# Performance work log

Measured on AMD Instinct MI355X. Metric: run time of the kernel, lower is better.

Reference implementation:

```python
import jax, jax.numpy as jnp
from jax import lax
import numpy as np

D_MODEL = 2048
BATCH = 1
SEQ = 16384
DEPTH = 2

D_FF = 5632
NORM_EPS = 1e-6
NEG = -1e30

A_HEADS = 4
A_DQK = 128
A_DV = 256
A_WIDTH = A_HEADS * A_DV
A_CHUNK = 64

B_HEADS = 8
B_Q_LORA = 384
B_KV_LORA = 256
B_NOPE = 128
B_ROPE = 64
B_DV = 128
B_QBLOCK = 128
ROPE_BASE = 10000.0

C_WIDTH = 1024
C_BLOCKS = 8
C_BLOCK_DIM = C_WIDTH // C_BLOCKS
C_CONV = 4
C_POW = 8.0

N_BRANCH = 3
BR_WIDTH = 1024

IN_SPLITS = (A_HEADS * A_DQK, A_HEADS * A_DQK, A_WIDTH, A_HEADS, A_HEADS, A_WIDTH,
             B_Q_LORA, B_KV_LORA, B_ROPE,
             C_WIDTH,
             N_BRANCH * D_MODEL)
N_IN = sum(IN_SPLITS)


def rmsnorm(x, g):
    xf = x.astype(jnp.float32)
    y = xf * lax.rsqrt(jnp.mean(xf * xf, axis=-1, keepdims=True) + NORM_EPS)
    return (y * g.astype(jnp.float32)).astype(x.dtype)


def swiglu(x, w_gate, w_up, w_down):
    return (jax.nn.silu(x @ w_gate) * (x @ w_up)) @ w_down


def apply_rope(x, cos, sin):
    xf = x.astype(jnp.float32)
    x1, x2 = jnp.split(xf, 2, axis=-1)
    return jnp.concatenate([x1 * cos - x2 * sin, x1 * sin + x2 * cos], axis=-1).astype(x.dtype)


def _to_chunks(t):
    b, s, h = t.shape[:3]
    t = t.reshape((b, s // A_CHUNK, A_CHUNK, h) + t.shape[3:])
    perm = (1, 0, 3, 2) + tuple(range(4, t.ndim))
    return t.transpose(perm)


def mlstm_chunkwise(q, k, v, i_pre, f_pre):
    b, s, h, _ = q.shape
    qf = q.astype(jnp.float32) * (A_DQK ** -0.5)
    kf = k.astype(jnp.float32)
    vf = v.astype(jnp.float32)
    log_i = i_pre.astype(jnp.float32)
    log_f = jax.nn.log_sigmoid(f_pre.astype(jnp.float32))
    xs = (_to_chunks(qf), _to_chunks(kf), _to_chunks(vf), _to_chunks(log_i), _to_chunks(log_f))
    causal = jnp.tril(jnp.ones((A_CHUNK, A_CHUNK), dtype=bool))

    def step(carry, inp):
        c_prev, n_prev, m_prev = carry
        qc, kc, vc, ic, lfc = inp
        bcum = jnp.cumsum(lfc, axis=-1)
        b_tot = bcum[..., -1]
        d_intra = bcum[..., :, None] - bcum[..., None, :] + ic[..., None, :]
        d_intra = jnp.where(causal, d_intra, NEG)
        d_inter = bcum + m_prev[..., None]
        m_t = jnp.maximum(jnp.max(d_intra, axis=-1), d_inter)
        w_intra = jnp.exp(d_intra - m_t[..., None])
        w_inter = jnp.exp(d_inter - m_t)
        sc = jnp.einsum('bhtd,bhsd->bhts', qc, kc) * w_intra
        num = (jnp.einsum('bhts,bhsv->bhtv', sc, vc)
               + w_inter[..., None] * jnp.einsum('bhtd,bhdv->bhtv', qc, c_prev))
        den = jnp.sum(sc, axis=-1) + w_inter * jnp.einsum('bhtd,bhd->bht', qc, n_prev)
        h_out = num / jnp.maximum(jnp.abs(den), jnp.exp(-m_t))[..., None]
        d_state = b_tot[..., None] - bcum + ic
        m_new = jnp.maximum(b_tot + m_prev, jnp.max(d_state, axis=-1))
        w_state = jnp.exp(d_state - m_new[..., None])
        w_prev = jnp.exp(b_tot + m_prev - m_new)
        c_new = w_prev[..., None, None] * c_prev + jnp.einsum('bhs,bhsd,bhsv->bhdv', w_state, kc, vc)
        n_new = w_prev[..., None] * n_prev + jnp.einsum('bhs,bhsd->bhd', w_state, kc)
        return (c_new, n_new, m_new), h_out

    init = (jnp.zeros((b, h, A_DQK, A_DV), jnp.float32),
            jnp.zeros((b, h, A_DQK), jnp.float32),
            jnp.full((b, h), NEG, jnp.float32))
    _, hs = lax.scan(step, init, xs)
    return hs.transpose(1, 0, 3, 2, 4).reshape(b, s, h, A_DV)


def mla_attention(q, k, v):
    b, s, h, dk = q.shape
    nb = s // B_QBLOCK
    scale = (B_NOPE + B_ROPE) ** -0.5
    qb = q.reshape(b, nb, B_QBLOCK, h, dk).transpose(1, 0, 2, 3, 4)
    kpos = jnp.arange(s)

    def block(args):
        qblk, start = args
        sc = jnp.einsum('bqhd,bkhd->bhqk', qblk, k).astype(jnp.float32) * scale
        qpos = start + jnp.arange(B_QBLOCK)
        sc = jnp.where(kpos[None, :] <= qpos[:, None], sc, NEG)
        p = jax.nn.softmax(sc, axis=-1)
        return jnp.einsum('bhqk,bkhd->bqhd', p.astype(v.dtype), v)

    out = lax.map(block, (qb, jnp.arange(nb) * B_QBLOCK))
    return out.transpose(1, 0, 2, 3, 4).reshape(b, s, h * B_DV)


def causal_depthwise_conv(x, w, bias):
    y = lax.conv_general_dilated(x, w[:, None, :].astype(x.dtype), window_strides=(1,),
                                 padding=[(C_CONV - 1, 0)],
                                 dimension_numbers=('NWC', 'WIO', 'NWC'),
                                 feature_group_count=x.shape[-1])
    return y + bias


def rg_lru(x, w_a, b_a, w_x, b_x, lam):
    b, s, c = x.shape
    xb = x.reshape(b, s, C_BLOCKS, C_BLOCK_DIM)
    r = jax.nn.sigmoid(jnp.einsum('bsnd,nde->bsne', xb, w_a).reshape(b, s, c) + b_a).astype(jnp.float32)
    gi = jax.nn.sigmoid(jnp.einsum('bsnd,nde->bsne', xb, w_x).reshape(b, s, c) + b_x).astype(jnp.float32)
    log_a = -C_POW * r * jax.nn.softplus(-lam.astype(jnp.float32))
    a = jnp.exp(log_a)
    u = jnp.sqrt(-jnp.expm1(2.0 * log_a)) * (gi * x.astype(jnp.float32))

    def combine(left, right):
        a1, b1 = left
        a2, b2 = right
        return a1 * a2, a2 * b1 + b2

    _, h = lax.associative_scan(combine, (a, u), axis=1)
    return h.astype(x.dtype)


def hybrid_layer(x, cos, sin, ffn1_norm, ffn1_w_gate, ffn1_w_up, ffn1_w_down, mix_norm, w_in,
                 mlstm_gate_bias, mlstm_out_norm, mla_q_norm, mla_w_uq, mla_kv_norm, mla_w_ukv,
                 lru_conv_w, lru_conv_b, lru_w_a, lru_b_a, lru_w_x, lru_b_x, lru_lambda,
                 w_branch, w_out, ffn2_norm, ffn2_w_gate, ffn2_w_up, ffn2_w_down):
    b, s, _ = x.shape
    x = x + 0.5 * swiglu(rmsnorm(x, ffn1_norm), ffn1_w_gate, ffn1_w_up, ffn1_w_down)

    u = rmsnorm(x, mix_norm)
    proj = u @ w_in
    offsets = np.cumsum(IN_SPLITS)[:-1].tolist()
    (a_q, a_k, a_v, a_i, a_f, a_o, b_cq, b_ckv, b_kr, c_x, gates) = jnp.split(proj, offsets, axis=-1)

    h_a = mlstm_chunkwise(a_q.reshape(b, s, A_HEADS, A_DQK), a_k.reshape(b, s, A_HEADS, A_DQK),
                          a_v.reshape(b, s, A_HEADS, A_DV),
                          a_i + mlstm_gate_bias[:A_HEADS], a_f + mlstm_gate_bias[A_HEADS:])
    h_a = rmsnorm(h_a, mlstm_out_norm.reshape(A_HEADS, A_DV)).reshape(b, s, A_WIDTH)
    y_a = (jax.nn.sigmoid(a_o.astype(jnp.float32)) * h_a).astype(x.dtype)

    q = (rmsnorm(b_cq, mla_q_norm) @ mla_w_uq).reshape(b, s, B_HEADS, B_NOPE + B_ROPE)
    q_nope, q_rope = jnp.split(q, [B_NOPE], axis=-1)
    q_rope = apply_rope(q_rope, cos[None, :, None, :], sin[None, :, None, :])
    kv = (rmsnorm(b_ckv, mla_kv_norm) @ mla_w_ukv).reshape(b, s, B_HEADS, B_NOPE + B_DV)
    k_nope, v_b = jnp.split(kv, [B_NOPE], axis=-1)
    k_rope = apply_rope(b_kr, cos[None], sin[None])
    k_b = jnp.concatenate([k_nope, jnp.broadcast_to(k_rope[:, :, None, :], (b, s, B_HEADS, B_ROPE))], axis=-1)
    q_b = jnp.concatenate([q_nope, q_rope], axis=-1)
    y_b = mla_attention(q_b, k_b, v_b)

    xc = causal_depthwise_conv(c_x, lru_conv_w, lru_conv_b)
    y_c = rg_lru(xc, lru_w_a, lru_b_a, lru_w_x, lru_b_x, lru_lambda)

    branches = jnp.stack([y_a, y_b, y_c], axis=2)
    proj_b = jnp.einsum('bsjc,jcd->bsjd', branches, w_branch)
    g = jax.nn.sigmoid(gates.reshape(b, s, N_BRANCH, D_MODEL))
    z = jnp.sum(g * proj_b, axis=2)
    x = x + z @ w_out

    x = x + 0.5 * swiglu(rmsnorm(x, ffn2_norm), ffn2_w_gate, ffn2_w_up, ffn2_w_down)
    return x


def setup_inputs(seed: int = 0) -> dict:
    key = jax.random.key(seed)
    ks = jax.random.split(key, 32)
    f32 = jnp.float32
    L = DEPTH

    def nrm(k, shape, fan_in):
        return jax.random.normal(k, shape, f32) * (fan_in ** -0.5)

    def gain(k, shape):
        return 1.0 + 0.01 * jax.random.normal(k, shape, f32)

    f_bias = jnp.linspace(3.0, 6.0, A_HEADS, dtype=f32)[None, :] + 0.01 * jax.random.normal(ks[7], (L, A_HEADS), f32)
    i_bias = 0.1 * jax.random.normal(ks[8], (L, A_HEADS), f32)
    a8 = jax.random.uniform(ks[20], (L, C_WIDTH), f32, 0.9, 0.999)
    a_base = a8 ** (1.0 / C_POW)
    lam = jnp.log(a_base) - jnp.log1p(-a_base)
    return {
        "x": jax.random.normal(ks[0], (BATCH, SEQ, D_MODEL), f32),
        "ffn1_norm": gain(ks[1], (L, D_MODEL)),
        "ffn1_w_gate": nrm(ks[2], (L, D_MODEL, D_FF), D_MODEL),
        "ffn1_w_up": nrm(ks[3], (L, D_MODEL, D_FF), D_MODEL),
        "ffn1_w_down": nrm(ks[4], (L, D_FF, D_MODEL), D_FF),
        "mix_norm": gain(ks[5], (L, D_MODEL)),
        "w_in": nrm(ks[6], (L, D_MODEL, N_IN), D_MODEL),
        "mlstm_gate_bias": jnp.concatenate([i_bias, f_bias], axis=-1),
        "mlstm_out_norm": gain(ks[9], (L, A_WIDTH)),
        "mla_q_norm": gain(ks[10], (L, B_Q_LORA)),
        "mla_w_uq": nrm(ks[11], (L, B_Q_LORA, B_HEADS * (B_NOPE + B_ROPE)), B_Q_LORA),
        "mla_kv_norm": gain(ks[12], (L, B_KV_LORA)),
        "mla_w_ukv": nrm(ks[13], (L, B_KV_LORA, B_HEADS * (B_NOPE + B_DV)), B_KV_LORA),
        "lru_conv_w": nrm(ks[14], (L, C_CONV, C_WIDTH), C_CONV),
        "lru_conv_b": 0.01 * jax.random.normal(ks[15], (L, C_WIDTH), f32),
        "lru_w_a": nrm(ks[16], (L, C_BLOCKS, C_BLOCK_DIM, C_BLOCK_DIM), C_BLOCK_DIM),
        "lru_b_a": 0.01 * jax.random.normal(ks[17], (L, C_WIDTH), f32),
        "lru_w_x": nrm(ks[18], (L, C_BLOCKS, C_BLOCK_DIM, C_BLOCK_DIM), C_BLOCK_DIM),
        "lru_b_x": 0.01 * jax.random.normal(ks[19], (L, C_WIDTH), f32),
        "lru_lambda": lam,
        "w_branch": nrm(ks[21], (L, N_BRANCH, BR_WIDTH, D_MODEL), BR_WIDTH),
        "w_out": nrm(ks[22], (L, D_MODEL, D_MODEL), D_MODEL),
        "ffn2_norm": gain(ks[23], (L, D_MODEL)),
        "ffn2_w_gate": nrm(ks[24], (L, D_MODEL, D_FF), D_MODEL),
        "ffn2_w_up": nrm(ks[25], (L, D_MODEL, D_FF), D_MODEL),
        "ffn2_w_down": nrm(ks[26], (L, D_FF, D_MODEL), D_FF),
        "final_norm": gain(ks[27], (D_MODEL,)),
    }


def reference(x, ffn1_norm, ffn1_w_gate, ffn1_w_up, ffn1_w_down, mix_norm, w_in,
              mlstm_gate_bias, mlstm_out_norm, mla_q_norm, mla_w_uq, mla_kv_norm, mla_w_ukv,
              lru_conv_w, lru_conv_b, lru_w_a, lru_b_a, lru_w_x, lru_b_x, lru_lambda,
              w_branch, w_out, ffn2_norm, ffn2_w_gate, ffn2_w_up, ffn2_w_down, final_norm):
    s = x.shape[1]
    pos = jnp.arange(s, dtype=jnp.float32)
    inv_freq = jnp.power(ROPE_BASE, -jnp.arange(0, B_ROPE, 2, dtype=jnp.float32) / B_ROPE)
    ang = pos[:, None] * inv_freq[None, :]
    cos, sin = jnp.cos(ang), jnp.sin(ang)
    for l in range(DEPTH):
        x = hybrid_layer(x, cos, sin, ffn1_norm[l], ffn1_w_gate[l], ffn1_w_up[l], ffn1_w_down[l],
                         mix_norm[l], w_in[l], mlstm_gate_bias[l], mlstm_out_norm[l],
                         mla_q_norm[l], mla_w_uq[l], mla_kv_norm[l], mla_w_ukv[l],
                         lru_conv_w[l], lru_conv_b[l], lru_w_a[l], lru_b_a[l], lru_w_x[l], lru_b_x[l],
# ... rest of the reference not shown
```

## Files before the change

### kernel.hip

```cpp
#include <hip/hip_runtime.h>
#include <hip/hip_cooperative_groups.h>
#include <cstdio>
#include <cstdint>
namespace cg = cooperative_groups;

#define DI __device__ __forceinline__
#define LAS __attribute__((address_space(3)))
typedef unsigned short bf16_t;
typedef short bf16x8 __attribute__((ext_vector_type(8)));
typedef short s16x4 __attribute__((ext_vector_type(4)));
typedef float f32x2 __attribute__((ext_vector_type(2)));
typedef float f32x4 __attribute__((ext_vector_type(4)));
typedef float f32x16 __attribute__((ext_vector_type(16)));
typedef unsigned u32x2 __attribute__((ext_vector_type(2)));
typedef unsigned u32x4 __attribute__((ext_vector_type(4)));
typedef __bf16 bf16x2_t __attribute__((ext_vector_type(2)));

constexpr int S = 16384, DM = 2048, FF = 5632, NIN = 10952, NP = 11008;
constexpr float EPS = 1e-6f;
constexpr int PC_Q = 0, PC_K = 512, PC_V = 1024, PC_O = 2048, PC_CQ = 3072, PC_CKV = 3456, PC_KR = 3712, PC_CX = 3776, PC_G = 4800, PC_I = 10944, PC_F = 10948;
constexpr float MQS = 0.08838834764831845f;
constexpr float AQS = 0.07216878364870322f * 1.4426950408889634f;

constexpr size_t MiB = 1u << 20;
// ... 476 lines not shown
            for (int g = 0; g < 4; ++g) { u32x2 w; w.x = pk2(acc[d][4 * g], acc[d][4 * g + 1]); w.y = pk2(acc[d][4 * g + 2], acc[d][4 * g + 3]); *(u32x2*)(cs + 32 * d + 8 * g + 4 * h) = w; }
        if (tid < 128) { float s = 0.f;
#pragma unroll 8
            for (int t = 0; t < 64; ++t) s += bf2f(*(LAS const bf16_t*)(Ks + t * 320 + tid * 2));
            SMALL[SM_DN + uid * 128 + tid] = s; }
        __syncthreads();
    }
}
DI void mlstm_b(LAS unsigned char* smem, bf16_t* CS, float* SMALL) {
    const int tid = opaque_tid();
    LAS float* dec = (LAS float*)smem; LAS float* inj = dec + 1024;
    LAS float* sbt = inj + 1024; LAS float* smc = sbt + 1024;
    sbt[tid] = SMALL[SM_BT + tid]; sbt[tid + 512] = SMALL[SM_BT + tid + 512]; smc[tid] = SMALL[SM_MC + tid]; smc[tid + 512] = SMALL[SM_MC + tid + 512];
    __syncthreads();
    if (tid < 4) { float m = -1e30f;
        for (int c = 0; c < 256; ++c) { const float bt = sbt[c * 4 + tid], M = smc[c * 4 + tid]; sbt[c * 4 + tid] = m;
            const float mn = fmaxf(bt + m, M); dec[tid * 256 + c] = __expf(bt + m - mn); inj[tid * 256 + c] = __expf(M - mn); m = mn; } }
    __syncthreads();
    if (blockIdx.x == 0) { SMALL[SM_MPREV + tid] = sbt[tid]; SMALL[SM_MPREV + tid + 512] = sbt[tid + 512]; }
    for (int e = blockIdx.x * 512 + tid; e < 131072; e += gridDim.x * 512) {
        const int hh = e >> 15, idx = e & 32767; bf16_t* pp = CS + (size_t)hh * 32768 + idx; float st = 0.f;
        bf16_t d[32];
#pragma unroll
        for (int i = 0; i < 32; ++i) d[i] = pp[(size_t)i * 131072];
#pragma unroll 1
        for (int c0 = 0; c0 < 256; c0 += 32) {
            bf16_t dn[32];
            const int cn = c0 + 32 < 256 ? c0 + 32 : c0;
#pragma unroll
            for (int i = 0; i < 32; ++i) dn[i] = pp[(size_t)(cn + i) * 131072];
            asm volatile("" ::: "memory");
#pragma unroll
            for (int i = 0; i < 32; ++i) { pp[(size_t)(c0 + i) * 131072] = f2bf(st); st = dec[hh * 256 + c0 + i] * st + inj[hh * 256 + c0 + i] * bf2f(d[i]); }
            asm volatile("" ::: "memory");
#pragma unroll
            for (int i = 0; i < 32; ++i) d[i] = dn[i];
        }
    }
    if (blockIdx.x == gridDim.x - 1) { const int hh = tid >> 7; float* pp = SMALL + SM_DN + tid; float st = 0.f;
#pragma unroll 1
        for (int c0 = 0; c0 < 256; c0 += 32) {
            float d[32];
#pragma unroll
            for (int i = 0; i < 32; ++i) d[i] = pp[(c0 + i) * 512];
            asm volatile("" ::: "memory");
#pragma unroll
            for (int i = 0; i < 32; ++i) { pp[(c0 + i) * 512] = st; st = dec[hh * 256 + c0 + i] * st + inj[hh * 256 + c0 + i] * d[i]; }
            asm volatile("" ::: "memory");
        } }
    __syncthreads();
}
DI void mlstm_c(LAS unsigned char* smem, const bf16_t* P, const float* gbias, const float* onorm, const bf16_t* CS, const float* SMALL, bf16_t* Y) {
    const int tid = opaque_tid(), lane = tid & 63, wid = tid >> 6, l31 = lane & 31, h = lane >> 5, q4 = (lane & 15) >> 2, p4 = lane & 3, blk = (lane >> 4) & 1;
    LAS float* sbc = (LAS float*)smem; LAS float* sav = sbc + 64; LAS float* snp = sbc + 128; LAS float* sx = sbc + 256;
    LAS unsigned char* Qs = smem + 2048;
    LAS unsigned char* Ks = Qs + 17408;
    LAS unsigned char* Vs = Ks + 17408;
    const int tb = wid & 1, dvq = wid >> 1, t = 32 * tb + l31, pr = pi32(l31);
    for (int uid = blockIdx.x; uid < 1024; uid += gridDim.x) {
        const int c = uid >> 2, hh = uid & 3; const size_t row0 = (size_t)c * 64;
        if (wid == 0) {
            const bf16_t* r = P + (row0 + lane) * NP;
            const float li = bf2f(r[PC_I + hh]) + gbias[hh], lf = logsigmoid_(bf2f(r[PC_F + hh]) + gbias[4 + hh]);
            const float bc = wave_incl_scan(lf, lane);
            sbc[lane] = bc; sav[lane] = li - bc;
        }
        if (tid >= 64 && tid < 192) snp[tid - 64] = SMALL[SM_DN + uid * 128 + tid - 64];
#pragma unroll
        for (int i = 0; i < 2; ++i) { const int id = tid + 512 * i, s = id >> 4, d8 = (id & 15) * 8;
            *(LAS u32x4*)(Qs + s * 272 + d8 * 2) = *(const u32x4*)(P + (row0 + s) * NP + PC_Q + hh * 128 + d8);
            *(LAS u32x4*)(Ks + s * 272 + d8 * 2) = *(const u32x4*)(P + (row0 + s) * NP + PC_K + hh * 128 + d8); }
#pragma unroll
        for (int i = 0; i < 4; ++i) { const int id = tid + 512 * i, s = id >> 5, d8 = (id & 31) * 8; *(LAS u32x4*)(Vs + s * 576 + d8 * 2) = *(const u32x4*)(P + (row0 + s) * NP + PC_V + hh * 256 + d8); }
        __syncthreads();
        const float mprev = SMALL[SM_MPREV + uid];
        bf16x8 qf[8];
#pragma unroll
        for (int ks = 0; ks < 8; ++ks) qf[ks] = *(const LAS bf16x8*)(Qs + t * 272 + (16 * ks + 8 * h) * 2);
        f32x16 st0, st1;
#pragma unroll
        for (int i = 0; i < 16; ++i) { st0[i] = 0.f; st1[i] = 0.f; }
#pragma unroll
        for (int ks = 0; ks < 8; ++ks) { const bf16x8 a0 = *(const LAS bf16x8*)(Ks + pr * 272 + (16 * ks + 8 * h) * 2); st0 = mfma32(a0, qf[ks], st0);
            if (tb) { const bf16x8 a1 = *(const LAS bf16x8*)(Ks + (32 + pr) * 272 + (16 * ks + 8 * h) * 2); st1 = mfma32(a1, qf[ks], st1); } }
        const float bt = sbc[t];
        float mx = -1e30f;
#pragma unroll
        for (int i = 0; i < 16; ++i) { const int s = 16 * (i >> 3) + 8 * h + (i & 7); if (s <= t) mx = fmaxf(mx, sav[s]); if (tb) mx = fmaxf(mx, (s + 32 <= t) ? sav[s + 32] : -1e30f); }
        mx = fmaxf(mx, __shfl_xor(mx, 32));
        const float mt = bt + fmaxf(mprev, mx);
        float den = 0.f;
#pragma unroll
        for (int i = 0; i < 16; ++i) { const int s = 16 * (i >> 3) + 8 * h + (i & 7);
            const float w0 = (s <= t) ? expf(bt + sav[s] - mt) * MQS : 0.f; st0[i] *= w0; den += st0[i];
            const float w1 = (tb && (s + 32 <= t)) ? expf(bt + sav[s + 32] - mt) * MQS : 0.f; st1[i] *= w1; den += st1[i]; }
        den += __shfl_xor(den, 32);
        float qn = 0.f;
#pragma unroll
        for (int ks = 0; ks < 8; ++ks)
#pragma unroll
            for (int j = 0; j < 8; ++j) qn += bf2f((bf16_t)qf[ks][j]) * snp[16 * ks + 8 * h + j];
        qn += __shfl_xor(qn, 32);
        const float wi = expf(bt + mprev - mt) * MQS;
        den += wi * qn;
        const float dinv = 1.f / fmaxf(fabsf(den), expf(-mt));
        bf16x8 pf[4];
        pf[0] = pack8(st0[0], st0[1], st0[2], st0[3], st0[4], st0[5], st0[6], st0[7]); pf[1] = pack8(st0[8], st0[9], st0[10], st0[11], st0[12], st0[13], st0[14], st0[15]);
        pf[2] = pack8(st1[0], st1[1], st1[2], st1[3], st1[4], st1[5], st1[6], st1[7]); pf[3] = pack8(st1[8], st1[9], st1[10], st1[11], st1[12], st1[13], st1[14], st1[15]);
        float hv[2][16]; float ss = 0.f;
#pragma unroll
        for (int db = 0; db < 2; ++db) { const int dvb = 2 * dvq + db;
            f32x16 a1, a2;
#pragma unroll
            for (int i = 0; i < 16; ++i) { a1[i] = 0.f; a2[i] = 0.f; }
#pragma unroll
            for (int sb = 0; sb < 2; ++sb)
#pragma unroll
                for (int kk = 0; kk < 2; ++kk) { if (sb <= tb) { const bf16x8 vf = tr_frag(Vs + (32 * sb + 16 * kk + 8 * h + q4) * 576 + (32 * dvb + 16 * blk) * 2 + 8 * p4, 576); a1 = mfma32(vf, pf[2 * sb + kk], a1); } }
            const bf16_t* cp = CS + (size_t)uid * 32768 + (32 * dvb + l31) * 128 + 8 * h;
#pragma unroll
            for (int ks = 0; ks < 8; ++ks) { const bf16x8 cf = *(const bf16x8*)(cp + 16 * ks); a2 = mfma32(cf, qf[ks], a2); }
#pragma unroll
            for (int i = 0; i < 16; ++i) { const float v = (a1[i] + wi * a2[i]) * dinv; hv[db][i] = v; ss += v * v; }
        }
        ss += __shfl_xor(ss, 32);
        if (h == 0) sx[(tb * 4 + dvq) * 32 + l31] = ss;
        __syncthreads();
        const float tot = (sx[(tb * 4 + 0) * 32 + l31] + sx[(tb * 4 + 1) * 32 + l31]) + (sx[(tb * 4 + 2) * 32 + l31] + sx[(tb * 4 + 3) * 32 + l31]);
        const float rstd = 1.f / sqrtf(tot * (1.f / 256.f) + EPS);
#pragma unroll
        for (int db = 0; db < 2; ++db)
#pragma unroll
            for (int g = 0; g < 4; ++g) { const int col = hh * 256 + 32 * (2 * dvq + db) + 8 * g + 4 * h;
                const f32x4 gn = *(const f32x4*)(onorm + col); const u32x2 og = *(const u32x2*)(P + (row0 + t) * NP + PC_O + col);
                const float o0 = hv[db][4 * g] * rstd * gn.x * sigmoidf_(bflo(og.x)), o1 = hv[db][4 * g + 1] * rstd * gn.y * sigmoidf_(bfhi(og.x));
                const float o2 = hv[db][4 * g + 2] * rstd * gn.z * sigmoidf_(bflo(og.y)), o3 = hv[db][4 * g + 3] * rstd * gn.w * sigmoidf_(bfhi(og.y));
                u32x2 w; w.x = pk2(o0, o1); w.y = pk2(o2, o3); *(u32x2*)(Y + (row0 + t) * 3072 + col) = w; }
        __syncthreads();
    }
}

DI void attn_unit(LAS unsigned char* smem, int hh, int qb, const bf16_t* Q, const bf16_t* KN, const bf16_t* P, const bf16_t* VT, bf16_t* Y) {
    const int tid = opaque_tid(), lane = tid & 63, wid = __builtin_amdgcn_readfirstlane(tid >> 6), l31 = lane & 31, h = lane >> 5;
    LAS unsigned char* Kb = smem; LAS unsigned char* Vb = smem + 51200;
    const int q0 = qb * 256, qw = q0 + 32 * wid, q = qw + l31, NT = 4 * qb + 4;
    bf16x8 qf[12];
#pragma unroll
    for (int ks = 0; ks < 12; ++ks) qf[ks] = *(const bf16x8*)(Q + (size_t)q * 1536 + hh * 192 + 16 * ks + 8 * h);
    f32x16 o[4];
#pragma unroll
    for (int d = 0; d < 4; ++d)
#pragma unroll
        for (int i = 0; i < 16; ++i) o[d][i] = 0.f;
    float mrun = -1e30f, lrun = 0.f;
    const bf16_t* ksrc[3]; size_t kstr[3]; int kdst[3];
#pragma unroll
    for (int i = 0; i < 3; ++i) { const int id = tid + 512 * i, row = id / 24, ch = id - row * 24;
        if (ch < 16) { ksrc[i] = KN + (size_t)row * 1024 + hh * 128 + 8 * ch; kstr[i] = (size_t)64 * 1024; } else { ksrc[i] = P + (size_t)row * NP + PC_KR + 8 * (ch - 16); kstr[i] = (size_t)64 * NP; }
        kdst[i] = row * 400 + ch * 16; }
    const bf16_t* vsrc[2]; int vdst[2];
#pragma unroll
    for (int i = 0; i < 2; ++i) { const int id = tid + 512 * i, d = id >> 3, ch = id & 7; vsrc[i] = VT + (size_t)(hh * 128 + d) * S + 8 * ch; vdst[i] = d * 144 + ch * 16; }
    u32x4 kr[3], vr[2];
#pragma unroll
    for (int i = 0; i < 3; ++i) kr[i] = *(const u32x4*)(ksrc[i]);
#pragma unroll
    for (int i = 0; i < 2; ++i) vr[i] = *(const u32x4*)(vsrc[i]);
#pragma unroll
    for (int i = 0; i < 3; ++i) *(LAS u32x4*)(Kb + kdst[i]) = kr[i];
#pragma unroll
    for (int i = 0; i < 2; ++i) *(LAS u32x4*)(Vb + vdst[i]) = vr[i];
    __syncthreads();
    const int koff = pi32(l31) * 400 + 16 * h, voff = l31 * 144 + 16 * h;
    for (int t = 0; t < NT; ++t) {
        const int cur = t & 1;
        if (t + 1 < NT) {
#pragma unroll
            for (int i = 0; i < 3; ++i) kr[i] = *(const u32x4*)(ksrc[i] + (size_t)(t + 1) * kstr[i]);
#pragma unroll
            for (int i = 0; i < 2; ++i) vr[i] = *(const u32x4*)(vsrc[i] + (size_t)(t + 1) * 64);
        }
        if (64 * t <= qw + 31) {
            LAS const unsigned char* kb = Kb + cur * 25600 + koff; LAS const unsigned char* vb = Vb + cur * 18432 + voff;
            f32x16 s0, s1;
#pragma unroll
            for (int i = 0; i < 16; ++i) { s0[i] = 0.f; s1[i] = 0.f; }
#pragma unroll
            for (int ks = 0; ks < 12; ++ks) { const bf16x8 a0 = *(const LAS bf16x8*)(kb + ks * 32), a1 = *(const LAS bf16x8*)(kb + 32 * 400 + ks * 32); s0 = mfma32(a0, qf[ks], s0); s1 = mfma32(a1, qf[ks], s1); }
            if (64 * t + 63 > qw) {
#pragma unroll
                for (int i = 0; i < 16; ++i) { const int kv = 64 * t + 16 * (i >> 3) + 8 * h + (i & 7); if (kv > q) s0[i] = -1e30f; if (kv + 32 > q) s1[i] = -1e30f; }
            }
            float mx = fmaxf(s0[0], s1[0]);
#pragma unroll
            for (int i = 1; i < 16; ++i) mx = fmaxf(mx, fmaxf(s0[i], s1[i]));
            mx = fmaxf(mx, __shfl_xor(mx, 32));
            const float mnew = fmaxf(mrun, mx), alpha = __builtin_amdgcn_exp2f(mrun - mnew);
            mrun = mnew;
            float rs = 0.f;
#pragma unroll
            for (int i = 0; i < 16; ++i) { s0[i] = __builtin_amdgcn_exp2f(s0[i] - mnew); s1[i] = __builtin_amdgcn_exp2f(s1[i] - mnew); rs += s0[i] + s1[i]; }
            lrun = lrun * alpha + rs;
#pragma unroll
            for (int d = 0; d < 4; ++d)
#pragma unroll
                for (int i = 0; i < 16; ++i) o[d][i] *= alpha;
            bf16x8 pf[4];
            pf[0] = pack8(s0[0], s0[1], s0[2], s0[3], s0[4], s0[5], s0[6], s0[7]); pf[1] = pack8(s0[8], s0[9], s0[10], s0[11], s0[12], s0[13], s0[14], s0[15]);
            pf[2] = pack8(s1[0], s1[1], s1[2], s1[3], s1[4], s1[5], s1[6], s1[7]); pf[3] = pack8(s1[8], s1[9], s1[10], s1[11], s1[12], s1[13], s1[14], s1[15]);
#pragma unroll
            for (int d = 0; d < 4; ++d)
#pragma unroll
                for (int kk = 0; kk < 4; ++kk) { const bf16x8 vf = *(const LAS bf16x8*)(vb + d * 32 * 144 + kk * 32); o[d] = mfma32(vf, pf[kk], o[d]); }
        }
        if (t + 1 < NT) {
#pragma unroll
            for (int i = 0; i < 3; ++i) *(LAS u32x4*)(Kb + (cur ^ 1) * 25600 + kdst[i]) = kr[i];
#pragma unroll
            for (int i = 0; i < 2; ++i) *(LAS u32x4*)(Vb + (cur ^ 1) * 18432 + vdst[i]) = vr[i];
        }
        __syncthreads();
    }
    lrun += __shfl_xor(lrun, 32);
    const float inv = 1.f / lrun;
    bf16_t* yp = Y + (size_t)q * 3072 + 1024 + hh * 128 + 4 * h;
#pragma unroll
    for (int d = 0; d < 4; ++d)
#pragma unroll
        for (int g = 0; g < 4; ++g) { u32x2 w; w.x = pk2(o[d][4 * g] * inv, o[d][4 * g + 1] * inv); w.y = pk2(o[d][4 * g + 2] * inv, o[d][4 * g + 3] * inv); *(u32x2*)(yp + 32 * d + 8 * g) = w; }
}


#define XB_TMO      128
#define XB_XCNT(j)  (256  + 64 * (j))
#define XB_XSUB(j)  (1280 + 64 * (j))
#define XB_XGEN(j)  (2304 + 64 * (j))
#define XB_TOP      3328
#define XB_TOPGEN   3392
#define XCD_BAR_WORDS 3456
#define XB_SPIN_CAP (1u << 23)
DI unsigned xb_ld(unsigned* p)              { return __hip_atomic_load(p, __ATOMIC_RELAXED, __HIP_MEMORY_SCOPE_AGENT); }
DI unsigned xb_add(unsigned* p, unsigned v) { return __hip_atomic_fetch_add(p, v, __ATOMIC_RELAXED, __HIP_MEMORY_SCOPE_AGENT); }
DI unsigned xb_xcc_id() { return (unsigned)__builtin_amdgcn_s_getreg((3 << 11) | 20) & 0xFu; }
#define XB_SPIN(cond, bar) do { unsigned _sp = 0; while (cond) { __builtin_amdgcn_s_sleep(1); \
    if ((++_sp & 255u) == 0u) { if (xb_ld(&(bar)[XB_TMO])) break; if (_sp > XB_SPIN_CAP) { atomicAdd(&(bar)[XB_TMO], 1u); break; } } } } while (0)
struct XcdBarrier { unsigned* bar; unsigned x; volatile LAS unsigned* st; };
DI XcdBarrier xcd_barrier_post(unsigned* bar, volatile LAS unsigned* st) {
    XcdBarrier b; b.bar = bar; b.x = xb_xcc_id(); b.st = st;
    if (threadIdx.x == 0) (void)xb_add(&bar[XB_XCNT(b.x)], 1u);
    return b;
}
DI void xcd_barrier_complete(unsigned* bar, unsigned x, unsigned& nloc, unsigned& nx) {
    const unsigned G = gridDim.x * gridDim.y * gridDim.z;
    unsigned sum, cnt, mine, sp = 0u;
    for (;;) {
        sum = 0u; cnt = 0u; mine = 0u;
#pragma unroll
        for (unsigned j = 0; j < 16; ++j) { const unsigned c = xb_ld(&bar[XB_XCNT(j)]); sum += c; cnt += (c > 0u) ? 1u : 0u; mine = (j == x) ? c : mine; }
        if (sum == G) break;
        __builtin_amdgcn_s_sleep(1);
        if ((++sp & 255u) == 0u) { if (xb_ld(&bar[XB_TMO])) break; if (sp > XB_SPIN_CAP) { atomicAdd(&bar[XB_TMO], 1u); break; } }
    }
    nloc = mine > 0u ? mine : 1u; nx = cnt > 0u ? cnt : 1u;
}
DI void xcd_barrier(const XcdBarrier& b) {
    asm volatile("s_waitcnt vmcnt(0)" ::: "memory");
    __syncthreads();
    if (threadIdx.x == 0) {
        unsigned* bar = b.bar;
        __builtin_amdgcn_s_waitcnt(0);
        unsigned nloc = b.st[0], nx = b.st[1];
        if (nloc == 0u) { xcd_barrier_complete(bar, b.x, nloc, nx); b.st[0] = nloc; b.st[1] = nx; }
        const unsigned old = xb_add(&bar[XB_XSUB(b.x)], 1u);
        const unsigned gen = old / nloc;
        if (old + 1u == (gen + 1u) * nloc) {
            __builtin_amdgcn_fence(__ATOMIC_RELEASE, "agent");
            asm volatile("s_waitcnt vmcnt(0)" ::: "memory");
            const unsigned og = xb_add(&bar[XB_TOP], 1u);
            const unsigned tg = og / nx;
            if (og + 1u == (tg + 1u) * nx) xb_add(&bar[XB_TOPGEN], 1u);
            else XB_SPIN(xb_ld(&bar[XB_TOPGEN]) == tg, bar);
            __builtin_amdgcn_fence(__ATOMIC_ACQUIRE, "agent");
            xb_add(&bar[XB_XGEN(b.x)], 1u);
            asm volatile("s_waitcnt vmcnt(0)" ::: "memory");
        } else {
            XB_SPIN(xb_ld(&bar[XB_XGEN(b.x)]) == gen, bar);
            __builtin_amdgcn_fence(__ATOMIC_ACQUIRE, "agent");
            asm volatile("s_waitcnt vmcnt(0)" ::: "memory");
        }
    }
    __syncthreads();
}

struct Params { const float* in[27]; float* out; unsigned char* ws; };

__global__ void __launch_bounds__(512, 2) mega_fwd(Params p) {
    extern __shared__ __attribute__((aligned(16))) unsigned char smem_raw[];
    LAS unsigned char* smem = (LAS unsigned char*)smem_raw;
    cg::grid_group grid = cg::this_grid();
    const int G = gridDim.x, bx = blockIdx.x;
    { const int t0 = opaque_tid(); if (t0 < 128) ((LAS unsigned*)(smem + 131072))[t0] = 0u; }
    __syncthreads();
    XcdBarrier bar = xcd_barrier_post((unsigned*)(p.ws + WS_CTL), (volatile LAS unsigned*)(smem + 131072) + 8);
    unsigned char* ws = p.ws;
    f32x2* TAB = (f32x2*)(ws + WS_TAB); float* SMALL = (float*)(ws + WS_SMALL);
    bf16_t* WFFGU = (bf16_t*)(ws + WS_WFFGU); bf16_t* WFFD = (bf16_t*)(ws + WS_WFFD); bf16_t* WIN = (bf16_t*)(ws + WS_WIN); bf16_t* WUQ = (bf16_t*)(ws + WS_WUQ);
    bf16_t* WUKV = (bf16_t*)(ws + WS_WUKV); bf16_t* WLRU = (bf16_t*)(ws + WS_WLRU); bf16_t* WBR = (bf16_t*)(ws + WS_WBR); bf16_t* WOUT = (bf16_t*)(ws + WS_WOUT);
    bf16_t* XN = (bf16_t*)(ws + WS_XN); bf16_t* P = (bf16_t*)(ws + WS_P); bf16_t* Hb = P; bf16_t* Qb = (bf16_t*)(ws + WS_Q); bf16_t* KN = (bf16_t*)(ws + WS_KN);
    bf16_t* VT = (bf16_t*)(ws + WS_VT); bf16_t* Y = (bf16_t*)(ws + WS_Y); bf16_t* XC = (bf16_t*)(ws + WS_XC); bf16_t* CS = (bf16_t*)(ws + WS_CS);

    for (int i = bx * 512 + opaque_tid(); i < S * 32; i += G * 512) { const int t = i >> 5, j = i & 31; const float ang = (float)t * INVF[j];
        double r = (double)ang * 0.15915494309189535; r -= __builtin_floor(r); const float fr = (float)r;
        TAB[i] = (f32x2){__builtin_amdgcn_cosf(fr), __builtin_amdgcn_sinf(fr)}; }

#pragma unroll 1
    for (int hl = 0; hl < 4; ++hl) {
        const int l = hl >> 1, second = hl & 1;
        const float* xin = hl == 0 ? p.in[0] : p.out;
        {
            const int nmat = second ? 3 : 26; int rot = 0;
#pragma unroll 1
            for (int mi = 0; mi < nmat; ++mi) {
                const float* src; int K, N, map; bf16_t* dst;
                if (mi == 0) { src = p.in[second ? 23 : 2] + (size_t)l * DM * FF; K = DM; N = FF; map = 1; dst = WFFGU; }
                else if (mi == 1) { src = p.in[second ? 24 : 3] + (size_t)l * DM * FF; K = DM; N = FF; map = 2; dst = WFFGU; }
                else if (mi == 2) { src = p.in[second ? 25 : 4] + (size_t)l * DM * FF; K = FF; N = DM; map = 0; dst = WFFD; }
                else if (mi == 3) { src = p.in[6] + (size_t)l * DM * NIN; K = DM; N = NIN; map = 3; dst = WIN; }
                else if (mi == 4) { src = p.in[10] + (size_t)l * 384 * 1536; K = 384; N = 1536; map = 4; dst = WUQ; }
                else if (mi == 5) { src = p.in[12] + (size_t)l * 256 * 2048; K = 256; N = 2048; map = 5; dst = WUKV; }
                else if (mi < 22) { const int k = mi - 6, n = k >> 1, wx = k & 1; src = p.in[wx ? 17 : 15] + (size_t)l * 131072 + n * 16384; K = 128; N = 128; map = 0; dst = WLRU + (size_t)(n * 256 + wx * 128) * 128; }
                else if (mi < 25) { const int j = mi - 22; src = p.in[20] + (size_t)l * 3 * 1024 * 2048 + (size_t)j * 1024 * 2048; K = 1024; N = 2048; map = 0; dst = WBR + (size_t)j * 2048 * 1024; }
                else { src = p.in[21] + (size_t)l * DM * DM; K = DM; N = DM; map = 0; dst = WOUT; }
                convert_mat(src, K, N, dst, map, rot);
            }
            rmsnorm_rows(xin, p.in[second ? 22 : 1] + l * DM, XN);
        }
        if (hl == 0) grid.sync(); else xcd_barrier(bar);
        { pg8::Gemm g{XN, WFFGU, S, 2 * FF, DM, DM, DM, 0}; pg8::StaticOrder so; so.init(S, 2 * FF, G, bx); pg8::EpiSwiglu E{Hb}; pg8::gemm_phase(smem, g, so, E); }
        xcd_barrier(bar);
        { pg8::Gemm g{Hb, WFFD, S, DM, FF, FF, FF, 0}; pg8::StaticOrder so; so.init(S, DM, G, bx); pg8::EpiRes E{xin, p.out, 0.5f}; pg8::gemm_phase(smem, g, so, E); }
        xcd_barrier(bar);
        if (!second) {
            const float* gbias = p.in[7] + l * 8;
            rmsnorm_rows(p.out, p.in[5] + l * DM, XN);
            xcd_barrier(bar);
            { pg8::Gemm g{XN, WIN, S, NP, DM, DM, DM, 0}; pg8::StaticOrder so; so.init(S, NP, G, bx); pg8::EpiStore E{P, NP}; pg8::gemm_phase(smem, g, so, E); }
            xcd_barrier(bar);
            if (bx == G - 1) { const float* lam = p.in[19] + l * 1024; for (int ch = opaque_tid(); ch < 1024; ch += 512) SMALL[SM_SP + ch] = -8.f * log1pf(expf(-lam[ch])); }
            mlstm_a(smem, P, gbias, CS, SMALL);
            prep_rows(P, p.in[9] + l * 384, p.in[11] + l * 256, p.in[13] + l * 4096, p.in[14] + l * 1024, TAB, XC);
            xcd_barrier(bar);
            mlstm_b(smem, CS, SMALL);
            { pg8::Gemm g{P + PC_CQ, WUQ, S, 1536, 384, NP, 384, 0}; pg8::StaticOrder so; so.init(S, 1536, G, bx); pg8::EpiQ E{Qb, TAB}; pg8::gemm_phase(smem, g, so, E); }
#pragma unroll 1
            for (int gi = 0; gi < 2; ++gi) {
                pg8::Gemm g; pg8::StaticOrder so; pg8::EpiStore E;
                if (gi == 0) { g = pg8::Gemm{P + PC_CKV, WUKV, S, 1024, 256, NP, 256, 0}; so.init(S, 1024, G, bx); E = pg8::EpiStore{KN, 1024}; }
                else { g = pg8::Gemm{WUKV + 1024 * 256, P + PC_CKV, 1024, S, 256, 256, NP, 0}; so.init(1024, S, G, bx); E = pg8::EpiStore{VT, S}; }
                pg8::gemm_phase(smem, g, so, E);
            }
            { pg8::Gemm g{XC, WLRU, S, 2048, 128, 1024, 128, 128}; pg8::StaticOrder so; so.init(S, 2048, G, bx); pg8::EpiLru E{XC, P + PC_CX, p.in[16] + l * 1024, p.in[18] + l * 1024, SMALL + SM_SP}; pg8::gemm_phase(smem, g, so, E); }
            xcd_barrier(bar);
            mlstm_c(smem, P, gbias, p.in[8] + l * 1024, CS, SMALL, Y);
            lru_p1(P + PC_CX, XC, SMALL + SM_CA, SMALL + SM_CH);
            xcd_barrier(bar);
            lru_p2(SMALL + SM_CA, SMALL + SM_CH, SMALL + SM_CARRY);
            for (int item = bx; item < 256; item += G) { const int hh = item & 7, pp = item >> 3;
#pragma unroll 1
                for (int half = 0; half < 2; ++half) attn_unit(smem, hh, half ? 63 - pp : pp, Qb, KN, P, VT, Y); }
            xcd_barrier(bar);
            lru_p3(P + PC_CX, XC, SMALL + SM_CARRY, Y);
#pragma unroll 1
            for (int j = 0; j < 3; ++j) {
                if (j == 2) xcd_barrier(bar);
                pg8::Gemm g{Y + j * 1024, WBR + (size_t)j * 2048 * 1024, S, DM, 1024, 3072, 1024, 0}; pg8::StaticOrder so; so.init(S, DM, G, bx); pg8::EpiMerge E{XN, P + PC_G + j * 2048, j == 0}; pg8::gemm_phase(smem, g, so, E);
            }
            xcd_barrier(bar);
            { pg8::Gemm g{XN, WOUT, S, DM, DM, DM, DM, 0}; pg8::StaticOrder so; so.init(S, DM, G, bx); pg8::EpiRes E{p.out, p.out, 1.0f}; pg8::gemm_phase(smem, g, so, E); }
            xcd_barrier(bar);
        }
    }
    final_norm_rows(p.out, p.in[26]);
}

// ... 23 lines not shown
```

Before: 9.375 ms.

## Pipeline MLA attention LDS fragment loads and use lazy softmax rescaling

Restructures the MLA attention inner loop. LDS fragment reads for the K and V operands are interleaved with MFMAs under scheduling barriers. The V tile becomes triple-buffered, and the block barrier waits only on LDS counters. Online-softmax rescaling of the output accumulators is now skipped unless the running max grows by more than a threshold, which cuts per-tile multiplies. The costs are more LDS use for the third V buffer and reliance on the bounded-exponent reasoning behind lazy rescaling for numerical safety.

```diff
diff --git a/kernel.hip b/kernel.hip
--- a/kernel.hip
+++ b/kernel.hip
@@ -652,41 +652,44 @@
     for (int d = 0; d < 4; ++d)
 #pragma unroll
         for (int i = 0; i < 16; ++i) o[d][i] = 0.f;
-    float mrun = -1e30f, lrun = 0.f;
-    const bf16_t* ksrc[3]; size_t kstr[3]; int kdst[3];
-#pragma unroll
-    for (int i = 0; i < 3; ++i) { const int id = tid + 512 * i, row = id / 24, ch = id - row * 24;
-        if (ch < 16) { ksrc[i] = KN + (size_t)row * 1024 + hh * 128 + 8 * ch; kstr[i] = (size_t)64 * 1024; } else { ksrc[i] = P + (size_t)row * NP + PC_KR + 8 * (ch - 16); kstr[i] = (size_t)64 * NP; }
-        kdst[i] = row * 400 + ch * 16; }
-    const bf16_t* vsrc[2]; int vdst[2];
-#pragma unroll
-    for (int i = 0; i < 2; ++i) { const int id = tid + 512 * i, d = id >> 3, ch = id & 7; vsrc[i] = VT + (size_t)(hh * 128 + d) * S + 8 * ch; vdst[i] = d * 144 + ch * 16; }
+    float mref = 0.f, lrun = 0.f; bool first = true;
+    const bf16_t* ksrc0; const bf16_t* ksrc2; const bf16_t* vsrc0; int kdst0, kdst2, vdst0;
+    { const int row = tid >> 4, ch = tid & 15; ksrc0 = KN + (size_t)row * 1024 + hh * 128 + 8 * ch; kdst0 = row * 400 + ch * 16; }
+    { const int row = tid >> 3, ch = tid & 7; ksrc2 = P + (size_t)row * NP + PC_KR + 8 * ch; kdst2 = row * 400 + 256 + ch * 16; }
+    { const int d = tid >> 3, ch = tid & 7; vsrc0 = VT + (size_t)(hh * 128 + d) * S + 8 * ch; vdst0 = d * 144 + ch * 16; }
     u32x4 kr[3], vr[2];
-#pragma unroll
-    for (int i = 0; i < 3; ++i) kr[i] = *(const u32x4*)(ksrc[i]);
-#pragma unroll
-    for (int i = 0; i < 2; ++i) vr[i] = *(const u32x4*)(vsrc[i]);
-#pragma unroll
-    for (int i = 0; i < 3; ++i) *(LAS u32x4*)(Kb + kdst[i]) = kr[i];
-#pragma unroll
-    for (int i = 0; i < 2; ++i) *(LAS u32x4*)(Vb + vdst[i]) = vr[i];
-    __syncthreads();
+#define ATT_LOAD(tt) do { kr[0] = *(const u32x4*)(ksrc0 + (size_t)(tt) * 65536); kr[1] = *(const u32x4*)(ksrc0 + (size_t)(tt) * 65536 + 32 * 1024); kr[2] = *(const u32x4*)(ksrc2 + (size_t)(tt) * (64 * NP)); \
+        vr[0] = *(const u32x4*)(vsrc0 + (size_t)(tt) * 64); vr[1] = *(const u32x4*)(vsrc0 + (size_t)(tt) * 64 + (size_t)64 * S); } while (0)
+#define ATT_WRITE(kbuf, vslot) do { *(LAS u32x4*)(Kb + (kbuf) * 25600 + kdst0) = kr[0]; *(LAS u32x4*)(Kb + (kbuf) * 25600 + kdst0 + 32 * 400) = kr[1]; *(LAS u32x4*)(Kb + (kbuf) * 25600 + kdst2) = kr[2]; \
+        *(LAS u32x4*)(Vb + (vslot) * 18432 + vdst0) = vr[0]; *(LAS u32x4*)(Vb + (vslot) * 18432 + vdst0 + 64 * 144) = vr[1]; } while (0)
+#define ATT_BAR() do { asm volatile("s_waitcnt lgkmcnt(0)" ::: "memory"); __builtin_amdgcn_s_barrier(); asm volatile("" ::: "memory"); } while (0)
+    ATT_LOAD(0);
+    ATT_WRITE(0, 0);
+    ATT_BAR();
     const int koff = pi32(l31) * 400 + 16 * h, voff = l31 * 144 + 16 * h;
+#define SB() __builtin_amdgcn_sched_barrier(0)
+#define KFR(kb, ks, b) (*(const LAS bf16x8*)((kb) + (b) * 32 * 400 + (ks) * 32))
+#define VFR(vb, d, kk) (*(const LAS bf16x8*)((vb) + (d) * 32 * 144 + (kk) * 32))
+    int vs = 0;
     for (int t = 0; t < NT; ++t) {
-        const int cur = t & 1;
-        if (t + 1 < NT) {
-#pragma unroll
-            for (int i = 0; i < 3; ++i) kr[i] = *(const u32x4*)(ksrc[i] + (size_t)(t + 1) * kstr[i]);
-#pragma unroll
-            for (int i = 0; i < 2; ++i) vr[i] = *(const u32x4*)(vsrc[i] + (size_t)(t + 1) * 64);
-        }
+        const int kc = t & 1, vn = vs == 2 ? 0 : vs + 1;
+        if (t + 1 < NT) ATT_LOAD(t + 1);
         if (64 * t <= qw + 31) {
-            LAS const unsigned char* kb = Kb + cur * 25600 + koff; LAS const unsigned char* vb = Vb + cur * 18432 + voff;
+            LAS const unsigned char* kb = Kb + kc * 25600 + koff; LAS const unsigned char* vb = Vb + vs * 18432 + voff;
             f32x16 s0, s1;
 #pragma unroll
             for (int i = 0; i < 16; ++i) { s0[i] = 0.f; s1[i] = 0.f; }
-#pragma unroll
-            for (int ks = 0; ks < 12; ++ks) { const bf16x8 a0 = *(const LAS bf16x8*)(kb + ks * 32), a1 = *(const LAS bf16x8*)(kb + 32 * 400 + ks * 32); s0 = mfma32(a0, qf[ks], s0); s1 = mfma32(a1, qf[ks], s1); }
+            bf16x8 fa[4], fb[4];
+            fa[0] = KFR(kb, 0, 0); fa[1] = KFR(kb, 0, 1); fa[2] = KFR(kb, 1, 0); fa[3] = KFR(kb, 1, 1); SB();
+#pragma unroll
+            for (int st = 0; st < 6; st += 2) {
+                fb[0] = KFR(kb, 2 * st + 2, 0); fb[1] = KFR(kb, 2 * st + 2, 1); fb[2] = KFR(kb, 2 * st + 3, 0); fb[3] = KFR(kb, 2 * st + 3, 1); SB();
+                s0 = mfma32(fa[0], qf[2 * st], s0); s1 = mfma32(fa[1], qf[2 * st], s1); s0 = mfma32(fa[2], qf[2 * st + 1], s0); s1 = mfma32(fa[3], qf[2 * st + 1], s1); SB();
+                if (st + 2 < 6) { fa[0] = KFR(kb, 2 * st + 4, 0); fa[1] = KFR(kb, 2 * st + 4, 1); fa[2] = KFR(kb, 2 * st + 5, 0); fa[3] = KFR(kb, 2 * st + 5, 1); }
+                else { fa[0] = VFR(vb, 0, 0); fa[1] = VFR(vb, 0, 1); fa[2] = VFR(vb, 0, 2); fa[3] = VFR(vb, 0, 3); }
+                SB();
+                s0 = mfma32(fb[0], qf[2 * st + 2], s0); s1 = mfma32(fb[1], qf[2 * st + 2], s1); s0 = mfma32(fb[2], qf[2 * st + 3], s0); s1 = mfma32(fb[3], qf[2 * st + 3], s1); SB();
+            }
             if (64 * t + 63 > qw) {
 #pragma unroll
                 for (int i = 0; i < 16; ++i) { const int kv = 64 * t + 16 * (i >> 3) + 8 * h + (i & 7); if (kv > q) s0[i] = -1e30f; if (kv + 32 > q) s1[i] = -1e30f; }
@@ -695,32 +698,41 @@
 #pragma unroll
             for (int i = 1; i < 16; ++i) mx = fmaxf(mx, fmaxf(s0[i], s1[i]));
             mx = fmaxf(mx, __shfl_xor(mx, 32));
-            const float mnew = fmaxf(mrun, mx), alpha = __builtin_amdgcn_exp2f(mrun - mnew);
-            mrun = mnew;
+            if (first || __any(mx - mref > 8.f)) {
+                const float dl = first ? mx : fmaxf(mx - mref, 0.f);
+                mref += dl;
+                if (!first) { const float f = __builtin_amdgcn_exp2f(-dl); lrun *= f;
+#pragma unroll
+                    for (int d = 0; d < 4; ++d)
+#pragma unroll
+                        for (int i = 0; i < 16; ++i) o[d][i] *= f; }
+                first = false; }
             float rs = 0.f;
 #pragma unroll
-            for (int i = 0; i < 16; ++i) { s0[i] = __builtin_amdgcn_exp2f(s0[i] - mnew); s1[i] = __builtin_amdgcn_exp2f(s1[i] - mnew); rs += s0[i] + s1[i]; }
-            lrun = lrun * alpha + rs;
-#pragma unroll
-            for (int d = 0; d < 4; ++d)
-#pragma unroll
-                for (int i = 0; i < 16; ++i) o[d][i] *= alpha;
+            for (int i = 0; i < 16; ++i) { s0[i] = __builtin_amdgcn_exp2f(s0[i] - mref); s1[i] = __builtin_amdgcn_exp2f(s1[i] - mref); rs += s0[i] + s1[i]; }
+            lrun += rs;
             bf16x8 pf[4];
             pf[0] = pack8(s0[0], s0[1], s0[2], s0[3], s0[4], s0[5], s0[6], s0[7]); pf[1] = pack8(s0[8], s0[9], s0[10], s0[11], s0[12], s0[13], s0[14], s0[15]);
             pf[2] = pack8(s1[0], s1[1], s1[2], s1[3], s1[4], s1[5], s1[6], s1[7]); pf[3] = pack8(s1[8], s1[9], s1[10], s1[11], s1[12], s1[13], s1[14], s1[15]);
-#pragma unroll
-            for (int d = 0; d < 4; ++d)
-#pragma unroll
-                for (int kk = 0; kk < 4; ++kk) { const bf16x8 vf = *(const LAS bf16x8*)(vb + d * 32 * 144 + kk * 32); o[d] = mfma32(vf, pf[kk], o[d]); }
-        }
-        if (t + 1 < NT) {
-#pragma unroll
-            for (int i = 0; i < 3; ++i) *(LAS u32x4*)(Kb + (cur ^ 1) * 25600 + kdst[i]) = kr[i];
-#pragma unroll
-            for (int i = 0; i < 2; ++i) *(LAS u32x4*)(Vb + (cur ^ 1) * 18432 + vdst[i]) = vr[i];
-        }
-        __syncthreads();
-    }
+            SB();
+            fb[0] = VFR(vb, 1, 0); fb[1] = VFR(vb, 1, 1); fb[2] = VFR(vb, 1, 2); fb[3] = VFR(vb, 1, 3); SB();
+            o[0] = mfma32(fa[0], pf[0], o[0]); o[0] = mfma32(fa[1], pf[1], o[0]); o[0] = mfma32(fa[2], pf[2], o[0]); o[0] = mfma32(fa[3], pf[3], o[0]); SB();
+            fa[0] = VFR(vb, 2, 0); fa[1] = VFR(vb, 2, 1); fa[2] = VFR(vb, 2, 2); fa[3] = VFR(vb, 2, 3); SB();
+            o[1] = mfma32(fb[0], pf[0], o[1]); o[1] = mfma32(fb[1], pf[1], o[1]); o[1] = mfma32(fb[2], pf[2], o[1]); o[1] = mfma32(fb[3], pf[3], o[1]); SB();
+            fb[0] = VFR(vb, 3, 0); fb[1] = VFR(vb, 3, 1); fb[2] = VFR(vb, 3, 2); fb[3] = VFR(vb, 3, 3); SB();
+            o[2] = mfma32(fa[0], pf[0], o[2]); o[2] = mfma32(fa[1], pf[1], o[2]); o[2] = mfma32(fa[2], pf[2], o[2]); o[2] = mfma32(fa[3], pf[3], o[2]); SB();
+            o[3] = mfma32(fb[0], pf[0], o[3]); o[3] = mfma32(fb[1], pf[1], o[3]); o[3] = mfma32(fb[2], pf[2], o[3]); o[3] = mfma32(fb[3], pf[3], o[3]); SB();
+        }
+        if (t + 1 < NT) ATT_WRITE(kc ^ 1, vn);
+        ATT_BAR();
+        vs = vn;
+    }
+#undef SB
+#undef KFR
+#undef VFR
+#undef ATT_LOAD
+#undef ATT_WRITE
+#undef ATT_BAR
     lrun += __shfl_xor(lrun, 32);
     const float inv = 1.f / lrun;
     bf16_t* yp = Y + (size_t)q * 3072 + 1024 + hh * 128 + 4 * h;
@@ -729,7 +741,6 @@
 #pragma unroll
         for (int g = 0; g < 4; ++g) { u32x2 w; w.x = pk2(o[d][4 * g] * inv, o[d][4 * g + 1] * inv); w.y = pk2(o[d][4 * g + 2] * inv, o[d][4 * g + 3] * inv); *(u32x2*)(yp + 32 * d + 8 * g) = w; }
 }
-
 
 #define XB_TMO      128
 #define XB_XCNT(j)  (256  + 64 * (j))
```

Result: no change. 9.273 ms (-1.1%).
